# Optimization experiments

Measured on AMD Instinct MI355X. Metric: run time of the kernel, lower is better.

The kernel has to match this reference:

```python
import math
import jax, jax.numpy as jnp
from jax import lax
import numpy as np

D_MODEL = 2048
BATCH = 2
SEQ = 4096
DEPTH = 2
DEC_BATCH = 1
DEC_SEQ = 8192

GRID_W = 64
Q_BLOCK = 128
EPS = 1e-6
ROPE_THETA = 10000.0
NUM_BUCKETS = 32
MAX_DISTANCE = 128
A_HEADS = 8
A_QK_DIM = 64
A_V_DIM = 128
A_OUT = A_HEADS * A_V_DIM
B_Q_HEADS = 8
B_KV_HEADS = 2
B_GROUP = B_Q_HEADS // B_KV_HEADS
B_DIM = 128
B_OUT = B_Q_HEADS * B_DIM
C_HEADS = 8
C_Q_RANK = 512
C_KV_RANK = 256
C_NOPE = 128
C_ROPE = 64
C_V = 128
C_OUT = C_HEADS * C_V
N_BRANCH = 3
X_HEADS = 4
X_DIM = 128
MEM_TOKENS = 256
D_FF = -(-8 * D_MODEL // (3 * 256)) * 256
IN_SIZES = (A_HEADS * 2 * A_QK_DIM, A_HEADS * 2 * A_QK_DIM, A_OUT,
            B_Q_HEADS * B_DIM, B_KV_HEADS * B_DIM, B_KV_HEADS * B_DIM,
            C_Q_RANK, C_KV_RANK, C_ROPE, N_BRANCH * D_MODEL)
IN_COLS = sum(IN_SIZES)


F32 = jnp.float32


def rms_norm(x, g):
    xf = x.astype(F32)
    y = xf * lax.rsqrt(jnp.mean(xf * xf, axis=-1, keepdims=True) + EPS)
    return (y * g.astype(F32)).astype(x.dtype)


def rope(x, pos):
    d = x.shape[-1]
    inv = ROPE_THETA ** (-jnp.arange(0, d, 2, dtype=F32) / d)
    ang = pos.astype(F32)[:, None] * inv[None, :]
    cos, sin = jnp.cos(ang).astype(x.dtype), jnp.sin(ang).astype(x.dtype)
    x1, x2 = jnp.split(x, 2, axis=-1)
    return jnp.concatenate([x1 * cos - x2 * sin, x1 * sin + x2 * cos], axis=-1)


def axial_rope(x, row_pos, col_pos):
    half = x.shape[-1] // 2
    return jnp.concatenate([rope(x[..., :half], row_pos), rope(x[..., half:], col_pos)], axis=-1)


def t5_bucket(rel):
    nb = NUM_BUCKETS // 2
    max_exact = nb // 2
    ret = (rel > 0).astype(jnp.int32) * nb
    n = jnp.abs(rel)
    nf = jnp.maximum(n, 1).astype(F32)
    large = max_exact + (jnp.log(nf / max_exact) / math.log(MAX_DISTANCE / max_exact)
                         * (nb - max_exact)).astype(jnp.int32)
    large = jnp.minimum(large, nb - 1)
    return ret + jnp.where(n < max_exact, n, large)


def sweep_blocks(block_fn, seq_len):
    out = lax.map(block_fn, jnp.arange(seq_len // Q_BLOCK))
    nblk, b, h, qb, dv = out.shape
    return out.transpose(1, 0, 3, 2, 4).reshape(b, nblk * qb, h, dv)


def diff_attention(q1, q2, k1, k2, v, rel_bias, lam):
    S = q1.shape[2]
    scale = A_QK_DIM ** -0.5
    kpos = jnp.arange(S)
    table = rel_bias.T.astype(F32)

    def block(i):
        s0 = i * Q_BLOCK
        qa = lax.dynamic_slice_in_dim(q1, s0, Q_BLOCK, axis=2)
        qb = lax.dynamic_slice_in_dim(q2, s0, Q_BLOCK, axis=2)
        qpos = s0 + jnp.arange(Q_BLOCK)
        bias = table[:, t5_bucket(kpos[None, :] - qpos[:, None])]
        p1 = jax.nn.softmax(jnp.einsum('bhqd,bhkd->bhqk', qa, k1, preferred_element_type=F32) * scale + bias, axis=-1)
        p2 = jax.nn.softmax(jnp.einsum('bhqd,bhkd->bhqk', qb, k2, preferred_element_type=F32) * scale + bias, axis=-1)
        return jnp.einsum('bhqk,bhkd->bhqd', (p1 - lam * p2).astype(v.dtype), v)

    return sweep_blocks(block, S)


def gqa_attention(q, k, v):
    b, n, g, S, d = q.shape
    scale = d ** -0.5

    def block(i):
        qb = lax.dynamic_slice_in_dim(q, i * Q_BLOCK, Q_BLOCK, axis=3)
        s = jnp.einsum('bngqd,bnkd->bngqk', qb, k, preferred_element_type=F32) * scale
        p = jax.nn.softmax(s, axis=-1)
        o = jnp.einsum('bngqk,bnkd->bngqd', p.astype(v.dtype), v)
        return o.reshape(b, n * g, Q_BLOCK, d)

    return sweep_blocks(block, S)


def mla_attention(q_nope, q_rope, k_nope, k_rope, v):
    S = q_nope.shape[2]
    scale = (C_NOPE + C_ROPE) ** -0.5

    def block(i):
        s0 = i * Q_BLOCK
        qn = lax.dynamic_slice_in_dim(q_nope, s0, Q_BLOCK, axis=2)
        qr = lax.dynamic_slice_in_dim(q_rope, s0, Q_BLOCK, axis=2)
        s = (jnp.einsum('bhqd,bhkd->bhqk', qn, k_nope, preferred_element_type=F32)
             + jnp.einsum('bhqr,bkr->bhqk', qr, k_rope, preferred_element_type=F32)) * scale
        p = jax.nn.softmax(s, axis=-1)
        return jnp.einsum('bhqk,bhkd->bhqd', p.astype(v.dtype), v)

    return sweep_blocks(block, S)


def memory_attention(h, m, w_q, w_kv, w_out):
    b, S, _ = h.shape
    M = m.shape[1]
    q = (h @ w_q).reshape(b, S, X_HEADS, X_DIM)
    kv = (m @ w_kv).reshape(b, M, 2, X_HEADS, X_DIM)
    k, v = kv[:, :, 0], kv[:, :, 1]
    s = jnp.einsum('bqhd,bkhd->bhqk', q, k, preferred_element_type=F32) * X_DIM ** -0.5
    p = jax.nn.softmax(s, axis=-1)
    o = jnp.einsum('bhqk,bkhd->bqhd', p.astype(v.dtype), v).reshape(b, S, X_HEADS * X_DIM)
    return o @ w_out


def _trunk(x, mem, rel_bias, g_mix_pre, g_mix_post, w_in, lam_q1, lam_k1, lam_q2, lam_k2, g_a_out,
           g_b_q, g_b_k, g_c_q, g_c_kv, w_c_q_up, w_c_kv_up, w_br_a, w_br_b, w_br_c, w_mix_out,
           g_x_pre, g_x_post, g_mem, w_x_q, w_x_kv, w_x_out,
           g_ffn_pre, g_ffn_post, w_ffn_gate, w_ffn_up, w_ffn_down):
    b, S, _ = x.shape
    rows = S // GRID_W
    rr, cc = jnp.meshgrid(jnp.arange(rows), jnp.arange(GRID_W), indexing='ij')
    row_pos, col_pos = rr.reshape(-1), cc.reshape(-1)
    tok_pos = jnp.arange(S)
    split_points = [int(v) for v in np.cumsum(IN_SIZES)[:-1]]
    for l in range(DEPTH):
        h = rms_norm(x, g_mix_pre[l])
        z = h @ w_in[l]
        a_q, a_k, a_v, b_q, b_k, b_v, c_qa, c_kva, c_kr, gates = jnp.split(z, split_points, axis=-1)

        lam_init = 0.8 - 0.6 * math.exp(-0.3 * l)
        lam = (jnp.exp(jnp.sum(lam_q1[l].astype(F32) * lam_k1[l].astype(F32)))
               - jnp.exp(jnp.sum(lam_q2[l].astype(F32) * lam_k2[l].astype(F32))) + lam_init)
        qa = a_q.reshape(b, S, A_HEADS, 2, A_QK_DIM).transpose(3, 0, 2, 1, 4)
        ka = a_k.reshape(b, S, A_HEADS, 2, A_QK_DIM).transpose(3, 0, 2, 1, 4)
        va = a_v.reshape(b, S, A_HEADS, A_V_DIM).transpose(0, 2, 1, 3)
        oa = diff_attention(qa[0], qa[1], ka[0], ka[1], va, rel_bias, lam)
        oa = (rms_norm(oa, g_a_out[l]) * (1.0 - lam_init)).reshape(b, S, A_OUT)

        qb = rms_norm(b_q.reshape(b, S, B_Q_HEADS, B_DIM), g_b_q[l]).transpose(0, 2, 1, 3)
        kb = rms_norm(b_k.reshape(b, S, B_KV_HEADS, B_DIM), g_b_k[l]).transpose(0, 2, 1, 3)
        vb = b_v.reshape(b, S, B_KV_HEADS, B_DIM).transpose(0, 2, 1, 3)
        qb = axial_rope(qb, row_pos, col_pos)
        kb = axial_rope(kb, row_pos, col_pos)
        ob = gqa_attention(qb.reshape(b, B_KV_HEADS, B_GROUP, S, B_DIM), kb, vb).reshape(b, S, B_OUT)

        cq = (rms_norm(c_qa, g_c_q[l]) @ w_c_q_up[l]).reshape(b, S, C_HEADS, C_NOPE + C_ROPE).transpose(0, 2, 1, 3)
        q_nope, q_rope = cq[..., :C_NOPE], rope(cq[..., C_NOPE:], tok_pos)
        ckv = (rms_norm(c_kva, g_c_kv[l]) @ w_c_kv_up[l]).reshape(b, S, C_HEADS, C_NOPE + C_V).transpose(0, 2, 1, 3)
        k_nope, vc = ckv[..., :C_NOPE], ckv[..., C_NOPE:]
        k_rope = rope(c_kr, tok_pos)
        oc = mla_attention(q_nope, q_rope, k_nope, k_rope, vc).reshape(b, S, C_OUT)

        g = jax.nn.sigmoid(gates.astype(F32)).astype(x.dtype).reshape(b, S, N_BRANCH, D_MODEL)
        merged = (g[:, :, 0] * (oa @ w_br_a[l]) + g[:, :, 1] * (ob @ w_br_b[l])
                  + g[:, :, 2] * (oc @ w_br_c[l]))
        x = x + rms_norm(merged @ w_mix_out[l], g_mix_post[l])

        h = rms_norm(x, g_x_pre[l])
        xo = memory_attention(h, rms_norm(mem, g_mem[l]), w_x_q[l], w_x_kv[l], w_x_out[l])
        x = x + rms_norm(xo, g_x_post[l])

        h = rms_norm(x, g_ffn_pre[l])
        f = (jax.nn.silu(h @ w_ffn_gate[l]) * (h @ w_ffn_up[l])) @ w_ffn_down[l]
        x = x + rms_norm(f, g_ffn_post[l])
    return x


def setup_inputs(seed: int = 0) -> dict:
    key = jax.random.key(seed)
    ks = iter(jax.random.split(key, 40))

    def nrm(shape, scale):
        return jax.random.normal(next(ks), shape, F32) * scale

    def gain(shape):
        return 1.0 + 0.02 * jax.random.normal(next(ks), shape, F32)

    L, D = DEPTH, D_MODEL
    return {
        "x_prompt": nrm((BATCH, SEQ, D), 1.0),
        "x_sample": nrm((DEC_BATCH, DEC_SEQ, D), 1.0),
        "mem_prompt": nrm((BATCH, MEM_TOKENS, D), 1.0),
        "mem_sample": nrm((DEC_BATCH, MEM_TOKENS, D), 1.0),
        "rel_bias": nrm((NUM_BUCKETS, A_HEADS), 0.5),
        "g_mix_pre": gain((L, D)),
        "g_mix_post": gain((L, D)),
        "w_in": nrm((L, D, IN_COLS), D ** -0.5),
        "lam_q1": nrm((L, A_QK_DIM), 0.1),
        "lam_k1": nrm((L, A_QK_DIM), 0.1),
        "lam_q2": nrm((L, A_QK_DIM), 0.1),
        "lam_k2": nrm((L, A_QK_DIM), 0.1),
        "g_a_out": gain((L, A_V_DIM)),
        "g_b_q": gain((L, B_DIM)),
        "g_b_k": gain((L, B_DIM)),
        "g_c_q": gain((L, C_Q_RANK)),
        "g_c_kv": gain((L, C_KV_RANK)),
        "w_c_q_up": nrm((L, C_Q_RANK, C_HEADS * (C_NOPE + C_ROPE)), C_Q_RANK ** -0.5),
        "w_c_kv_up": nrm((L, C_KV_RANK, C_HEADS * (C_NOPE + C_V)), C_KV_RANK ** -0.5),
        "w_br_a": nrm((L, A_OUT, D), A_OUT ** -0.5),
        "w_br_b": nrm((L, B_OUT, D), B_OUT ** -0.5),
        "w_br_c": nrm((L, C_OUT, D), C_OUT ** -0.5),
        "w_mix_out": nrm((L, D, D), D ** -0.5),
        "g_x_pre": gain((L, D)),
        "g_x_post": gain((L, D)),
        "g_mem": gain((L, D)),
        "w_x_q": nrm((L, D, X_HEADS * X_DIM), D ** -0.5),
        "w_x_kv": nrm((L, D, 2 * X_HEADS * X_DIM), D ** -0.5),
        "w_x_out": nrm((L, X_HEADS * X_DIM, D), (X_HEADS * X_DIM) ** -0.5),
        "g_ffn_pre": gain((L, D)),
        "g_ffn_post": gain((L, D)),
        "w_ffn_gate": nrm((L, D, D_FF), D ** -0.5),
        "w_ffn_up": nrm((L, D, D_FF), D ** -0.5),
        "w_ffn_down": nrm((L, D_FF, D), D_FF ** -0.5),
    }


def reference(x_prompt, x_sample, mem_prompt, mem_sample, rel_bias, g_mix_pre, g_mix_post, w_in,
              lam_q1, lam_k1, lam_q2, lam_k2, g_a_out, g_b_q, g_b_k, g_c_q, g_c_kv, w_c_q_up, w_c_kv_up,
              w_br_a, w_br_b, w_br_c, w_mix_out, g_x_pre, g_x_post, g_mem, w_x_q, w_x_kv, w_x_out,
              g_ffn_pre, g_ffn_post, w_ffn_gate, w_ffn_up, w_ffn_down):
    weights = (rel_bias, g_mix_pre, g_mix_post, w_in, lam_q1, lam_k1, lam_q2, lam_k2, g_a_out,
               g_b_q, g_b_k, g_c_q, g_c_kv, w_c_q_up, w_c_kv_up, w_br_a, w_br_b, w_br_c, w_mix_out,
               g_x_pre, g_x_post, g_mem, w_x_q, w_x_kv, w_x_out,
               g_ffn_pre, g_ffn_post, w_ffn_gate, w_ffn_up, w_ffn_down)
    y_prompt = _trunk(x_prompt, mem_prompt, *weights)
    y_sample = _trunk(x_sample, mem_sample, *weights)
    return (y_prompt, y_sample)
```

## Files before the change

kernel.hip:

```cpp
#include <hip/hip_runtime.h>
#include <hip/hip_cooperative_groups.h>
#include <cstdio>
#include <cstdint>
#include <type_traits>
namespace cg = cooperative_groups;

#ifndef REP_MASK
#define REP_MASK 0
#endif
#ifndef ATT_DMA
#define ATT_DMA 1
#endif
#ifndef NQR_C
#define NQR_C 4
#endif
#ifndef PIPE2_MODES
#define PIPE2_MODES 0
#endif
#ifndef ONE_LAUNCH
#define ONE_LAUNCH 1
#endif

typedef unsigned short bf16_t;
typedef short bf16x8 __attribute__((ext_vector_type(8)));
typedef short s16x4 __attribute__((ext_vector_type(4)));
typedef float f32x2 __attribute__((ext_vector_type(2)));
typedef float f32x4 __attribute__((ext_vector_type(4)));
typedef float f32x16 __attribute__((ext_vector_type(16)));
typedef unsigned u32x2 __attribute__((ext_vector_type(2)));
typedef unsigned u32x4 __attribute__((ext_vector_type(4)));
#define LAS __attribute__((address_space(3)))
#define DI __device__ __forceinline__

constexpr int T = 16384, DM = 2048, LDZ = 11776, NIN = 11584, DFF = 5632, NLAYER = 2;
constexpr int ZC_AQ = 0, ZC_AK = 1024, ZC_AV = 2048, ZC_BQ = 3072, ZC_BK = 4096, ZC_BV = 4352, ZC_CQA = 4608, ZC_CKVA = 5120, ZC_CKR = 5376, ZC_G = 5440;
constexpr float EPS = 1e-6f, LOG2E = 1.4426950408889634f;
constexpr int NTHR = 512;
constexpr int LDS_BYTES = 152064 + 512;
constexpr int NOSIG = 0x7fffffff;

constexpr size_t W1_IN = 0;
constexpr size_t W1_CQ = W1_IN + (size_t)LDZ * 2048 * 2;
constexpr size_t W1_CKV = W1_CQ + (size_t)1536 * 512 * 2;
constexpr size_t W1_BR = W1_CKV + (size_t)2048 * 256 * 2;
constexpr size_t W1_MIX = W1_BR + (size_t)3 * 2048 * 1024 * 2;
constexpr size_t W1_XQ = W1_MIX + (size_t)2048 * 2048 * 2;
constexpr size_t W1_XKV = W1_XQ + (size_t)512 * 2048 * 2;
constexpr size_t W1_XOUT = W1_XKV + (size_t)1024 * 2048 * 2;
constexpr size_t W1_END = W1_XOUT + (size_t)2048 * 512 * 2;
constexpr size_t WS_Z = W1_END;
constexpr size_t WS_XQ = WS_Z, WS_XATT = WS_Z + (size_t)T * 512 * 2, WS_U = WS_Z;
constexpr size_t WS_H = WS_Z + (size_t)T * LDZ * 2;
constexpr size_t WS_O = WS_H + (size_t)T * 2048 * 2;
constexpr size_t WS_TMP = WS_O;
constexpr size_t W2_GU = WS_O + (size_t)T * 2048 * 2;
constexpr size_t W2_DN = W2_GU + (size_t)11264 * 2048 * 2;
constexpr size_t WS_CQ = WS_O + (size_t)T * 3072 * 2;
constexpr size_t WS_OEND = WS_CQ + (size_t)T * 1536 * 2;
static_assert(W2_DN + (size_t)2048 * 5632 * 2 <= WS_OEND, "W2 fits");
constexpr size_t WS_ROPE = WS_OEND;
constexpr size_t WS_MEMN = WS_ROPE + (size_t)8192 * 32 * 8;
constexpr size_t WS_MEMKV = WS_MEMN + (size_t)768 * 2048 * 2;
constexpr size_t WS_CTL = WS_MEMKV + (size_t)768 * 1024 * 2;
constexpr size_t WS_XB = WS_CTL + 256;
constexpr size_t WS_END = WS_XB + 16384;

struct KArgs { const float* in[34]; float* out; unsigned char* ws; };
struct Params {
    LAS const unsigned long long* t; int tid;
    DI unsigned long long ld(int i) const { const unsigned long long v = t[i]; const unsigned lo = __builtin_amdgcn_readfirstlane((unsigned)v), hi = __builtin_amdgcn_readfirstlane((unsigned)(v >> 32)); return ((unsigned long long)hi << 32) | lo; }
    DI void* gp(int i) const { return (void*)(__attribute__((address_space(1))) void*)ld(i); }
    DI const float* in(int i) const { return (const float*)gp(i); }
    DI float* out() const { return (float*)gp(34); }
    DI unsigned char* ws() const { return (unsigned char*)gp(35); }
};
constexpr int PTAB_OFF = 152064;

DI unsigned cvtpk(float lo, float hi) { unsigned r; asm volatile("v_cvt_pk_bf16_f32 %0, %1, %2" : "=v"(r) : "v"(lo), "v"(hi)); return r; }
DI float bf2f(unsigned short b) { return __uint_as_float(((unsigned)b) << 16); }
DI float bflo(unsigned w) { return __uint_as_float(w << 16); }
DI float bfhi(unsigned w) { return __uint_as_float(w & 0xffff0000u); }
DI unsigned short f2bf(float f) { return (unsigned short)(cvtpk(f, f) & 0xffffu); }
template <int M> DI float sx(float v) { return __int_as_float(__builtin_amdgcn_ds_swizzle(__float_as_int(v), (M << 10) | 0x1f)); }
DI float half_sum(float v) { v += sx<16>(v); v += sx<8>(v); v += sx<4>(v); v += sx<2>(v); v += sx<1>(v); return v; }
DI float wave_sum(float v) { v = half_sum(v); auto rr = __builtin_amdgcn_permlane32_swap(__float_as_uint(v), __float_as_uint(v), false, false); return __uint_as_float(rr[0]) + __uint_as_float(rr[1]); }
DI float fsigmoid(float x) { return __builtin_amdgcn_rcpf(1.f + __expf(-x)); }
DI int fresh_tid(const Params& P) { int t = P.tid; asm volatile("" : "+v"(t)); return t; }
DI const float* xin_row(const Params& P, int t) { return t < 8192 ? P.in(0) + (size_t)t * DM : P.in(1) + (size_t)(t - 8192) * DM; }

namespace pg8 {
constexpr int BM = 256, BK = 64, HALF = 128, HTB = HALF * BK * 2, STAGE_BYTES = 8 * HTB, NXCD = 8, WGM = 8;
DI int lds_byte(int r, int c) { const int st = (r >> 4) * 2 + (c >> 5), rr = r & 15, cc = c & 31, ob = rr * 64 + cc * 2; return st * 1024 + (ob ^ (((ob >> 9) & 1) << 5)); }
DI void stage_rc(int b, int& R, int& C) { const int st = b / 1024, sb = b % 1024, swz = sb ^ (((sb >> 9) & 1) << 5); R = (st >> 1) * 16 + swz / 64; C = (st & 1) * 32 + (swz % 64) / 2; }
DI int perm32(int rho) { const int n = rho >> 4, i = rho & 15; return 8 * (i >> 2) + 4 * n + (i & 3); }

struct Unit { int pm, pn, seg; };
struct Gemm { const bf16_t* A; const bf16_t* Bt; int M, N, K, lda, nseg; long segA, segB; };

struct Order {
    int nM, nN, nwg, G, c, nseg;
    DI void init(int M, int N, int nseg_, int G_, int c_) { nM = M / BM; nN = N / BM; nwg = nM * nN; G = G_; c = c_; nseg = nseg_; }
    DI bool next(int i, Unit& u) const {
        const int rd = i / nseg; u.seg = i - rd * nseg;
        const long L = (long)rd * G + c; if (L >= nwg) return false;
        int wgid = (int)L; { const int q = nwg / NXCD, r = nwg % NXCD, xcd = wgid % NXCD, off = wgid / NXCD; wgid = (xcd < r ? xcd * (q + 1) : r * (q + 1) + (xcd - r) * q) + off; }
        const int nig = WGM * nN, gid = wgid / nig, fm = gid * WGM, gsz = (nM - fm) < WGM ? (nM - fm) : WGM;
        u.pm = fm + ((wgid % nig) % gsz); u.pn = (wgid % nig) / gsz; return true;
    }
};

template <class Epi>
DI void gemm_phase(LAS unsigned char* lds, const Gemm g, const Order& S, const Epi& E, const int tid) {
    const int wid = __builtin_amdgcn_readfirstlane(tid >> 6), lane = tid & 63, wr = wid >> 2, wc = wid & 3, fr = lane & 15, fq = lane >> 4;
    const int K = g.K, nt = K / BK;
    unsigned voffA[2], voffB[2];
#pragma unroll
    for (int i = 0; i < 2; ++i) { int R, C; stage_rc(tid * 16 + i * 8192, R, C); const int Rb = (R & ~31) + perm32(R & 31);
        voffA[i] = (unsigned)(R * g.lda + C) * 2u; voffB[i] = (unsigned)(Rb * K + C) * 2u; }
// ... 657 lines not shown
#pragma unroll
        for (int i = 0; i < 8; ++i) { float* tp = tile + u0 * 4160 + (r + 8 * i) * 65 + cc; tp[0] = v[i][0]; tp[1] = v[i][1]; tp[2] = v[i][2]; tp[3] = v[i][3]; }
        __syncthreads();
#pragma unroll
        for (int u = 0; u < 4; ++u) {
            float x[8];
#pragma unroll
            for (int j = 0; j < 8; ++j) x[j] = tile[u * 4160 + (kc + j) * 65 + wn];
            const int n = n0 + u * 64 + wn; const int drow = mode == 0 ? n : ((n >> 7) * 256 + (mode == 2 ? 128 : 0) + (n & 127));
            u32x4 w; w.x = cvtpk(x[0], x[1]); w.y = cvtpk(x[2], x[3]); w.z = cvtpk(x[4], x[5]); w.w = cvtpk(x[6], x[7]);
            *(u32x4*)(dst + (size_t)drow * K + k0 + kc) = w;
        }
    }
}
DI void convert_jobs(const Params& P, int l, int jlo, int jhi, unsigned char* shm) {
    const int tid_ = fresh_tid(P);
    float* tile = (float*)shm; unsigned char* ws = P.ws();
#pragma nounroll
    for (int j = jlo; j < jhi; ++j) {
        int ii, K, N, Npad, mode = 0; size_t off;
        switch (j) {
        case 0: ii = 7; K = 2048; N = NIN; Npad = LDZ; off = W1_IN; break;
        case 1: ii = 17; K = 512; N = 1536; Npad = 1536; off = W1_CQ; break;
        case 2: ii = 18; K = 256; N = 2048; Npad = 2048; off = W1_CKV; break;
        case 3: ii = 19; K = 1024; N = 2048; Npad = 2048; off = W1_BR; break;
        case 4: ii = 20; K = 1024; N = 2048; Npad = 2048; off = W1_BR + (size_t)2048 * 1024 * 2; break;
        case 5: ii = 21; K = 1024; N = 2048; Npad = 2048; off = W1_BR + (size_t)2 * 2048 * 1024 * 2; break;
        case 6: ii = 22; K = 2048; N = 2048; Npad = 2048; off = W1_MIX; break;
        case 7: ii = 26; K = 2048; N = 512; Npad = 512; off = W1_XQ; break;
        case 8: ii = 27; K = 2048; N = 1024; Npad = 1024; off = W1_XKV; break;
        case 9: ii = 28; K = 512; N = 2048; Npad = 2048; off = W1_XOUT; break;
        case 10: ii = 31; K = 2048; N = DFF; Npad = DFF; off = W2_GU; mode = 1; break;
        case 11: ii = 32; K = 2048; N = DFF; Npad = DFF; off = W2_GU; mode = 2; break;
        default: ii = 33; K = DFF; N = 2048; Npad = 2048; off = W2_DN; break;
        }
        cvt_job(P.in(ii) + (size_t)l * K * N, K, N, Npad, (bf16_t*)(ws + off), mode, tile, tid_);
    }
}
DI void norm_rows(const Params& P, int nrows, int srcsel  , const float* g, bf16_t* dst) {
    const int tid_ = fresh_tid(P);
    const int wid = tid_ >> 6, lane = tid_ & 63;
    for (int t = blockIdx.x * 8 + wid; t < nrows; t += gridDim.x * 8) {
        const float* src = srcsel == 0 ? xin_row(P, t) : (t < 512 ? P.in(2) + (size_t)t * DM : P.in(3) + (size_t)(t - 512) * DM);
        f32x4 v[8]; float ss = 0.f;
#pragma unroll
        for (int j = 0; j < 8; ++j) { v[j] = *(const f32x4*)(src + j * 256 + lane * 4); ss += v[j][0] * v[j][0] + v[j][1] * v[j][1] + v[j][2] * v[j][2] + v[j][3] * v[j][3]; }
        ss = wave_sum(ss); const float rn = rsqrtf(ss * (1.f / 2048.f) + EPS);
#pragma unroll
        for (int j = 0; j < 8; ++j) { const f32x4 gg = *(const f32x4*)(g + j * 256 + lane * 4);
            u32x2 w; w.x = cvtpk(v[j][0] * rn * gg[0], v[j][1] * rn * gg[1]); w.y = cvtpk(v[j][2] * rn * gg[2], v[j][3] * rn * gg[3]);
            *(u32x2*)(dst + (size_t)t * DM + j * 256 + lane * 4) = w; }
    }
}
DI void norm_res(const Params& P, bool first, const bf16_t* tmp, const float* gpost, const float* gpre, bf16_t* h) {
    const int tid_ = fresh_tid(P);
    const int wid = tid_ >> 6, lane = tid_ & 63;
    for (int t = blockIdx.x * 8 + wid; t < T; t += gridDim.x * 8) {
        const float* xs = first ? xin_row(P, t) : P.out() + (size_t)t * DM; float* xd = P.out() + (size_t)t * DM;
        f32x4 y[8]; float ss = 0.f;
#pragma unroll
        for (int j = 0; j < 8; ++j) { const u32x2 w = *(const u32x2*)(tmp + (size_t)t * DM + j * 256 + lane * 4);
            y[j] = (f32x4){bflo(w.x), bfhi(w.x), bflo(w.y), bfhi(w.y)}; ss += y[j][0] * y[j][0] + y[j][1] * y[j][1] + y[j][2] * y[j][2] + y[j][3] * y[j][3]; }
        ss = wave_sum(ss); const float rn = rsqrtf(ss * (1.f / 2048.f) + EPS);
        float s2 = 0.f;
#pragma unroll
        for (int j = 0; j < 8; ++j) { const f32x4 gg = *(const f32x4*)(gpost + j * 256 + lane * 4); const f32x4 xv = *(const f32x4*)(xs + j * 256 + lane * 4);
#pragma unroll
            for (int q = 0; q < 4; ++q) { y[j][q] = xv[q] + y[j][q] * rn * gg[q]; s2 += y[j][q] * y[j][q]; }
            *(f32x4*)(xd + j * 256 + lane * 4) = y[j]; }
        if (gpre) { s2 = wave_sum(s2); const float r2 = rsqrtf(s2 * (1.f / 2048.f) + EPS);
#pragma unroll
            for (int j = 0; j < 8; ++j) { const f32x4 gg = *(const f32x4*)(gpre + j * 256 + lane * 4);
                u32x2 w; w.x = cvtpk(y[j][0] * r2 * gg[0], y[j][1] * r2 * gg[1]); w.y = cvtpk(y[j][2] * r2 * gg[2], y[j][3] * r2 * gg[3]);
                *(u32x2*)(h + (size_t)t * DM + j * 256 + lane * 4) = w; } }
    }
}
DI void prep_phase(const Params& P, int l) {
    const int tid_ = fresh_tid(P);
    const int wid = tid_ >> 6, lane = tid_ & 63, half = lane >> 5, j = lane & 31;
    bf16_t* z = (bf16_t*)(P.ws() + WS_Z); const f32x2* rope = (const f32x2*)(P.ws() + WS_ROPE);
    const float* gbq = P.in(13) + l * 128; const float* gbk = P.in(14) + l * 128; const float* gcq = P.in(15) + l * 512; const float* gckv = P.in(16) + l * 256;
    float gq[4], gk[4], gcqv[8], gckvv[4];
#pragma unroll
    for (int i = 0; i < 4; ++i) { gq[i] = gbq[4 * j + i]; gk[i] = gbk[4 * j + i]; gckvv[i] = gckv[lane * 4 + i]; }
#pragma unroll
    for (int q = 0; q < 8; ++q) gcqv[q] = gcq[lane * 8 + q];
    const bool isx2 = (j >> 3) & 1; const bool iscol = (j >> 4) & 1; const int fo = 4 * (j & 7);
    constexpr int NTK = 2;
    const int stride = gridDim.x * 8;
    for (int t0 = blockIdx.x * 8 + wid; t0 < T; t0 += NTK * stride) {
        u32x2 hv[NTK][5], wkv[NTK], wkr[NTK]; u32x4 wq[NTK]; f32x4 ca[NTK], cb[NTK], ka[NTK], kb2[NTK];
#pragma unroll
        for (int r = 0; r < NTK; ++r) { const int t = t0 + r * stride; const bf16_t* zr = z + (size_t)t * LDZ;
            const int s = t < 4096 ? t : (t < 8192 ? t - 4096 : t - 8192);
            const f32x4* rp = (const f32x4*)(rope + (size_t)(iscol ? (s & 63) : (s >> 6)) * 32 + fo); ca[r] = rp[0]; cb[r] = rp[1];
            const f32x4* kp = (const f32x4*)(rope + (size_t)s * 32 + fo); ka[r] = kp[0]; kb2[r] = kp[1];
#pragma unroll
            for (int it = 0; it < 5; ++it) { const int hh = it * 2 + half; const int base = hh < 8 ? ZC_BQ + hh * 128 : ZC_BK + (hh - 8) * 128;
                hv[r][it] = *(const u32x2*)(zr + base + 4 * j); }
            wq[r] = *(const u32x4*)(zr + ZC_CQA + lane * 8); wkv[r] = *(const u32x2*)(zr + ZC_CKVA + lane * 4);
            wkr[r] = *(const u32x2*)(zr + ZC_CKR + 4 * (lane & 15)); }
#pragma unroll
        for (int r = 0; r < NTK; ++r) { const int t = t0 + r * stride; bf16_t* zr = z + (size_t)t * LDZ;
            const float cs_c[4] = {ca[r][0], ca[r][2], cb[r][0], cb[r][2]}, cs_s[4] = {ca[r][1], ca[r][3], cb[r][1], cb[r][3]};
#pragma unroll
            for (int it = 0; it < 5; ++it) { const int hh = it * 2 + half; const int base = hh < 8 ? ZC_BQ + hh * 128 : ZC_BK + (hh - 8) * 128; const bool isq = hh < 8;
                float y[4] = {bflo(hv[r][it].x), bfhi(hv[r][it].x), bflo(hv[r][it].y), bfhi(hv[r][it].y)};
                float ss = half_sum(y[0] * y[0] + y[1] * y[1] + y[2] * y[2] + y[3] * y[3]); const float rn = rsqrtf(ss * (1.f / 128.f) + EPS);
                float o[4];
#pragma unroll
                for (int i = 0; i < 4; ++i) { y[i] *= rn * (isq ? gq[i] : gk[i]); const float pt = sx<8>(y[i]);
                    o[i] = isx2 ? fmaf(pt, cs_s[i], y[i] * cs_c[i]) : fmaf(-pt, cs_s[i], y[i] * cs_c[i]); }
                u32x2 w; w.x = cvtpk(o[0], o[1]); w.y = cvtpk(o[2], o[3]); *(u32x2*)(zr + base + 4 * j) = w; }
            { const u32x4 w = wq[r]; float x[8] = {bflo(w.x), bfhi(w.x), bflo(w.y), bfhi(w.y), bflo(w.z), bfhi(w.z), bflo(w.w), bfhi(w.w)};
              float ss = 0.f;
#pragma unroll
              for (int q = 0; q < 8; ++q) ss += x[q] * x[q];
              ss = wave_sum(ss); const float rn = rsqrtf(ss * (1.f / 512.f) + EPS);
#pragma unroll
              for (int q = 0; q < 8; ++q) x[q] *= rn * gcqv[q];
              u32x4 o; o.x = cvtpk(x[0], x[1]); o.y = cvtpk(x[2], x[3]); o.z = cvtpk(x[4], x[5]); o.w = cvtpk(x[6], x[7]); *(u32x4*)(zr + ZC_CQA + lane * 8) = o; }
            { const u32x2 w = wkv[r]; float x[4] = {bflo(w.x), bfhi(w.x), bflo(w.y), bfhi(w.y)};
              float ss = wave_sum(x[0] * x[0] + x[1] * x[1] + x[2] * x[2] + x[3] * x[3]); const float rn = rsqrtf(ss * (1.f / 256.f) + EPS);
#pragma unroll
              for (int q = 0; q < 4; ++q) x[q] *= rn * gckvv[q];
              u32x2 o; o.x = cvtpk(x[0], x[1]); o.y = cvtpk(x[2], x[3]); *(u32x2*)(zr + ZC_CKVA + lane * 4) = o; }
            {
              const float kc[4] = {ka[r][0], ka[r][2], kb2[r][0], kb2[r][2]}, ks[4] = {ka[r][1], ka[r][3], kb2[r][1], kb2[r][3]};
              const float y[4] = {bflo(wkr[r].x), bfhi(wkr[r].x), bflo(wkr[r].y), bfhi(wkr[r].y)}; float o[4];
#pragma unroll
              for (int i = 0; i < 4; ++i) { const float pt = sx<8>(y[i]); o[i] = isx2 ? fmaf(pt, ks[i], y[i] * kc[i]) : fmaf(-pt, ks[i], y[i] * kc[i]); }
              if (lane < 16) { u32x2 w; w.x = cvtpk(o[0], o[1]); w.y = cvtpk(o[2], o[3]); *(u32x2*)(zr + ZC_CKR + 4 * lane) = w; } }
        }
    }
}
DI int t5_bucket(int rel) {
    const int n = rel < 0 ? -rel : rel; int b;
    if (n < 8) b = n; else if (n < 12) b = 8; else if (n < 16) b = 9; else if (n < 23) b = 10; else if (n < 32) b = 11; else if (n < 46) b = 12; else if (n < 64) b = 13; else if (n < 91) b = 14; else b = 15;
    return (rel > 0 ? 16 : 0) + b;
}
DI void init_phase(const Params& P, unsigned char* shm) {
    const int tid_ = fresh_tid(P);
    unsigned char* ws = P.ws();
    if (blockIdx.x == 0) {
        int* ctl = (int*)(ws + WS_CTL);
        if (tid_ < 16) ctl[tid_] = 0;
        { unsigned* xbw = (unsigned*)(ws + WS_XB); for (int i = tid_; i < 3456; i += NTHR) xbw[i] = 0u; }
        if (tid_ >= 64 && tid_ < 128) { const int i = tid_ - 64;
            for (int l = 0; l < NLAYER; ++l) {
                const float s1 = wave_sum(P.in(8)[l * 64 + i] * P.in(9)[l * 64 + i]), s2 = wave_sum(P.in(10)[l * 64 + i] * P.in(11)[l * 64 + i]);
                const float lam_init = l == 0 ? 0.2f : 0.35550907f;
                if (i == 0) ((float*)(ctl + 16))[l] = __expf(s1) - __expf(s2) + lam_init; } }
    }
    f32x2* rope = (f32x2*)(ws + WS_ROPE);
    for (int idx = blockIdx.x * NTHR + tid_; idx < 8192 * 32; idx += gridDim.x * NTHR) {
        const int pos = idx >> 5, i = idx & 31;
        const float inv = __builtin_amdgcn_exp2f(-(float)i * 0.41524101186092029f);
        const float ang = (float)pos * inv;
        const float kk = rintf(ang * 0.15915494309189535f);
        float rr = fmaf(-kk, 6.28125f, ang); rr = fmaf(-kk, 0.0019353071795864769f, rr);
        const float rev = rr * 0.15915494309189535f;
        rope[idx] = (f32x2){__builtin_amdgcn_cosf(rev), __builtin_amdgcn_sinf(rev)};
    }
}

template <int TYPE>
DI void attn_phase(const Params& P, int l, unsigned char* shm, const int rep, const bool cross = false) {
    const int tid_ = fresh_tid(P);
    unsigned char* ws = P.ws(); int* ctl = (int*)(ws + WS_CTL);
    bf16_t* z = (bf16_t*)(ws + WS_Z); bf16_t* ckv = (bf16_t*)(ws + WS_H); bf16_t* cq = (bf16_t*)(ws + WS_CQ); bf16_t* o = (bf16_t*)(ws + WS_O);
    int* sidx = (int*)(shm + ATT_IDX); float* tab = (float*)(shm + ATT_TAB);
    for (;;) {
        __syncthreads();
        if (tid_ == 0) *sidx = atomicAdd(ctl + (l * 4 + (cross ? 3 : TYPE)) * 2 + rep, 1);
        __syncthreads();
        const int idx = *sidx;
        if (idx >= (cross ? 256 : 512)) break;
        const bool sample = idx < 256; const int w = idx & 255, head = w >> 5, qbl = w & 31;
        const int t0 = (sample ? 32 + qbl : qbl) * 256;
        const int seqstart = sample ? 8192 : (qbl < 16 ? 0 : 4096), seqlen = sample ? 8192 : 4096;
        AttnArgs a; a.tid = tid_; a.qpos0 = t0 - seqstart; a.seq = seqlen; a.tab = tab; a.rope = nullptr; a.K2 = nullptr; a.ldk2 = 0; a.map = 0; a.lam = 0.f; a.ga = nullptr; a.oscale = 1.f;
        if constexpr (TYPE == 0) {
            const float lam_init = l == 0 ? 0.2f : 0.35550907f;
            a.lam = ((const float*)(ctl + 16))[l]; a.ga = P.in(12) + l * 128; a.oscale = 1.f - lam_init;
            const float* rb = P.in(4);
// ... 60 lines not shown
DI void xcd_barrier(unsigned* bar, volatile LAS unsigned* st) {
    asm volatile("s_waitcnt vmcnt(0)" ::: "memory");
    __syncthreads();
    if (threadIdx.x == 0) {
        const unsigned x = xb_xcc_id();
        __builtin_amdgcn_s_waitcnt(0);
        unsigned nloc = st[0], nx = st[1];
        if (nloc == 0u) { xcd_complete(bar, x, nloc, nx); st[0] = nloc; st[1] = nx; }
        const unsigned old = xb_add(&bar[XB_XSUB(x)], 1u);
        const unsigned gen = old / nloc;
        if (old + 1u == (gen + 1u) * nloc) {
            __builtin_amdgcn_fence(__ATOMIC_RELEASE, "agent");
            asm volatile("s_waitcnt vmcnt(0)" ::: "memory");
            const unsigned og = xb_add(&bar[XB_TOP], 1u);
            const unsigned tg = og / nx;
            if (og + 1u == (tg + 1u) * nx) xb_add(&bar[XB_TOPGEN], 1u);
            else XB_SPIN(xb_ld(&bar[XB_TOPGEN]) == tg, bar);
            __builtin_amdgcn_fence(__ATOMIC_ACQUIRE, "agent");
            xb_add(&bar[XB_XGEN(x)], 1u);
            asm volatile("s_waitcnt vmcnt(0)" ::: "memory");
        } else {
            XB_SPIN(xb_ld(&bar[XB_XGEN(x)]) == gen, bar);
            __builtin_amdgcn_fence(__ATOMIC_ACQUIRE, "agent");
            asm volatile("s_waitcnt vmcnt(0)" ::: "memory");
        }
    }
    __syncthreads();
}

DI void gbar(unsigned* bar, unsigned target) {
    asm volatile("s_waitcnt vmcnt(0)" ::: "memory");
    __syncthreads();
    if (threadIdx.x == 0) {
        __builtin_amdgcn_fence(__ATOMIC_RELEASE, "agent");
        asm volatile("s_waitcnt vmcnt(0)" ::: "memory");
        __hip_atomic_fetch_add(bar, 1u, __ATOMIC_RELAXED, __HIP_MEMORY_SCOPE_AGENT);
        while (__hip_atomic_load(bar, __ATOMIC_RELAXED, __HIP_MEMORY_SCOPE_AGENT) < target) __builtin_amdgcn_s_sleep(1);
        __builtin_amdgcn_fence(__ATOMIC_ACQUIRE, "agent");
        asm volatile("s_waitcnt vmcnt(0)" ::: "memory");
    }
    __syncthreads();
}

constexpr int NPH = 1 + 16 * NLAYER;
DI void run_phase(const Params& P, int ph, unsigned char* shm, const int rep) {
    unsigned char* ws = P.ws();
    bf16_t* z = (bf16_t*)(ws + WS_Z); bf16_t* h = (bf16_t*)(ws + WS_H); bf16_t* tmp = (bf16_t*)(ws + WS_TMP);
    const int l = ph == 0 ? 0 : (ph - 1) / 16, s = ph == 0 ? -1 : (ph - 1) % 16;
    const bool more = l + 1 < NLAYER;
    if (s == -1) init_phase(P, shm);
    if (s == 8 || s == 12 || s == 15) {
        const int gi_post = s == 8 ? 6 : (s == 12 ? 24 : 30), gi_pre = s == 8 ? 23 : (s == 12 ? 29 : 5);
        const bool has_pre = s != 15 || more;
        norm_res(P, s == 8 && l == 0, tmp, P.in(gi_post) + l * DM, has_pre ? P.in(gi_pre) + (s == 15 ? l + 1 : l) * DM : nullptr, h);
    }
    { int jlo = 0, jhi = 0, lw = l;
      if (s == -1) { jhi = 10; } else if (s == 8) { jlo = 10; jhi = 13; } else if (s == 15 && more) { jhi = 10; lw = l + 1; }
      if (jhi > jlo) convert_jobs(P, lw, jlo, jhi, shm); }
    if (s == -1) norm_rows(P, T, 0, P.in(5), h);
    if (s == -1 || (s == 15 && more)) norm_rows(P, 768, 1, P.in(25) + (s == -1 ? 0 : l + 1) * DM, (bf16_t*)(ws + WS_MEMN));
    if (s == 1) prep_phase(P, l);
    { const int ng = (s == 0 || s == 2) ? 2 : ((s == 6 || s == 7 || s == 9 || s == 11 || s == 13 || s == 14) ? 1 : 0);
#pragma nounroll
      for (int gi = 0; gi < ng; ++gi) {
          unsigned char* w = P.ws();
          bf16_t* zz = (bf16_t*)(w + WS_Z); bf16_t* hh = (bf16_t*)(w + WS_H); bf16_t* tt = (bf16_t*)(w + WS_TMP);
          GD d; gd_set(d, hh, DM, (const bf16_t*)(w + W1_MIX), T, DM, DM, tt, DM);
          switch (s * 2 + gi) {
          case 0: gd_set(d, hh, DM, (const bf16_t*)(w + W1_IN), T, LDZ, DM, zz, LDZ, 0, ZC_G); break;
          case 1: gd_set(d, (const bf16_t*)(w + WS_MEMN), DM, (const bf16_t*)(w + W1_XKV), 768, 1024, DM, (bf16_t*)(w + WS_MEMKV), 1024); d.coff = (int)gridDim.x / 2; break;
          case 4: gd_set(d, zz + ZC_CQA, LDZ, (const bf16_t*)(w + W1_CQ), T, 1536, 512, (bf16_t*)(w + WS_CQ), 1536); break;
          case 5: gd_set(d, zz + ZC_CKVA, LDZ, (const bf16_t*)(w + W1_CKV), T, 2048, 256, hh, 2048); break;
          case 12: gd_set(d, (const bf16_t*)(w + WS_O), 3072, (const bf16_t*)(w + W1_BR), T, DM, 1024, hh, DM, 2); d.nseg = 3; d.segA = 1024; d.segB = (long)2048 * 1024; d.Z = zz; break;
          case 18: gd_set(d, hh, DM, (const bf16_t*)(w + W1_XQ), T, 512, DM, (bf16_t*)(w + WS_XQ), 512); break;
          case 22: gd_set(d, (const bf16_t*)(w + WS_XATT), 512, (const bf16_t*)(w + W1_XOUT), T, DM, 512, tt, DM); break;
          case 26: gd_set(d, hh, DM, (const bf16_t*)(w + W2_GU), T, 2 * DFF, DM, (bf16_t*)(w + WS_U), DFF, 1); break;
          case 28: gd_set(d, (const bf16_t*)(w + WS_U), DFF, (const bf16_t*)(w + W2_DN), T, DM, DFF, tt, DM); break;
          default: break;
          }
          run_gemm(fresh_tid(P), shm, d); }
    }
    if (s == 3) attn_phase<0>(P, l, shm, rep);
    if (s == 3) attn_phase<1>(P, l, shm, rep);
    if (s == 3 || s == 10) attn_phase<2>(P, l, shm, rep, s == 10);
}

__global__ __launch_bounds__(NTHR, 2) void mega(KArgs A, int ph_lo, int ph_hi) {
    extern __shared__ __attribute__((aligned(16))) unsigned char shm[];
    cg::grid_group grid = cg::this_grid();
    { LAS unsigned long long* pt = (LAS unsigned long long*)(shm + PTAB_OFF);
#pragma unroll
      for (int i = 0; i < 34; ++i) if (threadIdx.x == i) pt[i] = (unsigned long long)A.in[i];
      if (threadIdx.x == 34) pt[34] = (unsigned long long)A.out;
      if (threadIdx.x == 35) pt[35] = (unsigned long long)A.ws;
      if (threadIdx.x == 36) { ((LAS unsigned*)(shm + PTAB_OFF + 384))[0] = 0u; ((LAS unsigned*)(shm + PTAB_OFF + 384))[1] = 0u; }
      __syncthreads(); }
    Params P; P.t = (LAS const unsigned long long*)(shm + PTAB_OFF);
    volatile LAS unsigned* xst = (volatile LAS unsigned*)(shm + PTAB_OFF + 384);
    const int wave_s = __builtin_amdgcn_readfirstlane((int)(threadIdx.x >> 6));
    int nbar = 0;
    for (int ph = ph_lo; ph < ph_hi; ++ph) {
        if (ph > 0 && (((ph - 1) % 16) == 4 || ((ph - 1) % 16) == 5)) continue;
        const int nrep = (REP_MASK != 0 && ph > 0 && ((REP_MASK >> ((ph - 1) % 16)) & 1)) ? 2 : 1;
        for (int rep = 0; rep < nrep; ++rep) {
            if (ph > ph_lo || rep > 0) { unsigned* xbw = (unsigned*)(P.ws() + WS_XB); if (nbar == 0) { grid.sync(); xcd_post(xbw); } else xcd_barrier(xbw, xst); ++nbar; }
            { int l_; asm volatile("v_mbcnt_lo_u32_b32 %0, -1, 0\n\tv_mbcnt_hi_u32_b32 %0, -1, %0" : "=v"(l_)); P.tid = wave_s * 64 + l_; }
            run_phase(P, ph, shm, rep);
// ... 29 lines not shown
```

Measured before the change: 9.239 ms.

## Keep residual stream in bf16 workspace and rewrite prep rotary indexing

The residual stream between sublayers is now stored as bf16 in a new workspace buffer. Only the final sublayer writes the fp32 output, so intermediate residual reads and writes move half the bytes. The prep phase also changes its lane-to-element mapping: each lane now handles strided scalar elements instead of 4-wide vectors, and the rotary pair swizzle is replaced by direct half-split pairs. Rounding the residual to bf16 at every sublayer adds precision loss, and the scalar bf16 loads and stores in prep may be less efficient.

```diff
diff --git a/kernel.hip b/kernel.hip
--- a/kernel.hip
+++ b/kernel.hip
@@ -63,7 +63,9 @@
 constexpr size_t WS_MEMKV = WS_MEMN + (size_t)768 * 2048 * 2;
 constexpr size_t WS_CTL = WS_MEMKV + (size_t)768 * 1024 * 2;
 constexpr size_t WS_XB = WS_CTL + 256;
-constexpr size_t WS_END = WS_XB + 16384;
+constexpr size_t WS_X16 = WS_XB + 16384;
+constexpr size_t WS_END = WS_X16 + (size_t)T * 2048 * 2;
+static_assert(WS_END <= (size_t)4 * 2 * 2048 * 11584 * 4, "workspace budget: 4 x the largest input (w_in)");
 
 struct KArgs { const float* in[34]; float* out; unsigned char* ws; };
 struct Params {
@@ -827,22 +829,34 @@
             *(u32x2*)(dst + (size_t)t * DM + j * 256 + lane * 4) = w; }
     }
 }
-DI void norm_res(const Params& P, bool first, const bf16_t* tmp, const float* gpost, const float* gpre, bf16_t* h) {
+DI void norm_res(const Params& P, bool src_in, bool dst_out, const bf16_t* tmp, const float* gpost, const float* gpre, bf16_t* h) {
     const int tid_ = fresh_tid(P);
     const int wid = tid_ >> 6, lane = tid_ & 63;
+    bf16_t* x16 = (bf16_t*)(P.ws() + WS_X16);
     for (int t = blockIdx.x * 8 + wid; t < T; t += gridDim.x * 8) {
-        const float* xs = first ? xin_row(P, t) : P.out() + (size_t)t * DM; float* xd = P.out() + (size_t)t * DM;
         f32x4 y[8]; float ss = 0.f;
 #pragma unroll
         for (int j = 0; j < 8; ++j) { const u32x2 w = *(const u32x2*)(tmp + (size_t)t * DM + j * 256 + lane * 4);
             y[j] = (f32x4){bflo(w.x), bfhi(w.x), bflo(w.y), bfhi(w.y)}; ss += y[j][0] * y[j][0] + y[j][1] * y[j][1] + y[j][2] * y[j][2] + y[j][3] * y[j][3]; }
+        f32x4 xv[8];
+        if (src_in) { const float* xs = xin_row(P, t);
+#pragma unroll
+            for (int j = 0; j < 8; ++j) xv[j] = *(const f32x4*)(xs + j * 256 + lane * 4);
+        } else {
+#pragma unroll
+            for (int j = 0; j < 8; ++j) { const u32x2 w = *(const u32x2*)(x16 + (size_t)t * DM + j * 256 + lane * 4); xv[j] = (f32x4){bflo(w.x), bfhi(w.x), bflo(w.y), bfhi(w.y)}; } }
         ss = wave_sum(ss); const float rn = rsqrtf(ss * (1.f / 2048.f) + EPS);
         float s2 = 0.f;
 #pragma unroll
-        for (int j = 0; j < 8; ++j) { const f32x4 gg = *(const f32x4*)(gpost + j * 256 + lane * 4); const f32x4 xv = *(const f32x4*)(xs + j * 256 + lane * 4);
-#pragma unroll
-            for (int q = 0; q < 4; ++q) { y[j][q] = xv[q] + y[j][q] * rn * gg[q]; s2 += y[j][q] * y[j][q]; }
-            *(f32x4*)(xd + j * 256 + lane * 4) = y[j]; }
+        for (int j = 0; j < 8; ++j) { const f32x4 gg = *(const f32x4*)(gpost + j * 256 + lane * 4);
+#pragma unroll
+            for (int q = 0; q < 4; ++q) { y[j][q] = xv[j][q] + y[j][q] * rn * gg[q]; s2 += y[j][q] * y[j][q]; } }
+        if (dst_out) { float* xd = P.out() + (size_t)t * DM;
+#pragma unroll
+            for (int j = 0; j < 8; ++j) *(f32x4*)(xd + j * 256 + lane * 4) = y[j];
+        } else {
+#pragma unroll
+            for (int j = 0; j < 8; ++j) { u32x2 w; w.x = cvtpk(y[j][0], y[j][1]); w.y = cvtpk(y[j][2], y[j][3]); *(u32x2*)(x16 + (size_t)t * DM + j * 256 + lane * 4) = w; } }
         if (gpre) { s2 = wave_sum(s2); const float r2 = rsqrtf(s2 * (1.f / 2048.f) + EPS);
 #pragma unroll
             for (int j = 0; j < 8; ++j) { const f32x4 gg = *(const f32x4*)(gpre + j * 256 + lane * 4);
@@ -857,36 +871,32 @@
     const float* gbq = P.in(13) + l * 128; const float* gbk = P.in(14) + l * 128; const float* gcq = P.in(15) + l * 512; const float* gckv = P.in(16) + l * 256;
     float gq[4], gk[4], gcqv[8], gckvv[4];
 #pragma unroll
-    for (int i = 0; i < 4; ++i) { gq[i] = gbq[4 * j + i]; gk[i] = gbk[4 * j + i]; gckvv[i] = gckv[lane * 4 + i]; }
+    for (int i = 0; i < 4; ++i) { gq[i] = gbq[j + 32 * i]; gk[i] = gbk[j + 32 * i]; gckvv[i] = gckv[lane * 4 + i]; }
 #pragma unroll
     for (int q = 0; q < 8; ++q) gcqv[q] = gcq[lane * 8 + q];
-    const bool isx2 = (j >> 3) & 1; const bool iscol = (j >> 4) & 1; const int fo = 4 * (j & 7);
     constexpr int NTK = 2;
     const int stride = gridDim.x * 8;
     for (int t0 = blockIdx.x * 8 + wid; t0 < T; t0 += NTK * stride) {
-        u32x2 hv[NTK][5], wkv[NTK], wkr[NTK]; u32x4 wq[NTK]; f32x4 ca[NTK], cb[NTK], ka[NTK], kb2[NTK];
+        unsigned hv[NTK][5][4], kr1[NTK], kr2[NTK]; u32x4 wq[NTK]; u32x2 wkv[NTK]; f32x2 cr[NTK], cc[NTK], ct[NTK];
 #pragma unroll
         for (int r = 0; r < NTK; ++r) { const int t = t0 + r * stride; const bf16_t* zr = z + (size_t)t * LDZ;
             const int s = t < 4096 ? t : (t < 8192 ? t - 4096 : t - 8192);
-            const f32x4* rp = (const f32x4*)(rope + (size_t)(iscol ? (s & 63) : (s >> 6)) * 32 + fo); ca[r] = rp[0]; cb[r] = rp[1];
-            const f32x4* kp = (const f32x4*)(rope + (size_t)s * 32 + fo); ka[r] = kp[0]; kb2[r] = kp[1];
+            cr[r] = rope[(s >> 6) * 32 + j]; cc[r] = rope[(s & 63) * 32 + j]; ct[r] = rope[s * 32 + j];
 #pragma unroll
             for (int it = 0; it < 5; ++it) { const int hh = it * 2 + half; const int base = hh < 8 ? ZC_BQ + hh * 128 : ZC_BK + (hh - 8) * 128;
-                hv[r][it] = *(const u32x2*)(zr + base + 4 * j); }
+#pragma unroll
+                for (int i = 0; i < 4; ++i) hv[r][it][i] = zr[base + j + 32 * i]; }
             wq[r] = *(const u32x4*)(zr + ZC_CQA + lane * 8); wkv[r] = *(const u32x2*)(zr + ZC_CKVA + lane * 4);
-            wkr[r] = *(const u32x2*)(zr + ZC_CKR + 4 * (lane & 15)); }
+            kr1[r] = zr[ZC_CKR + j]; kr2[r] = zr[ZC_CKR + 32 + j]; }
 #pragma unroll
         for (int r = 0; r < NTK; ++r) { const int t = t0 + r * stride; bf16_t* zr = z + (size_t)t * LDZ;
-            const float cs_c[4] = {ca[r][0], ca[r][2], cb[r][0], cb[r][2]}, cs_s[4] = {ca[r][1], ca[r][3], cb[r][1], cb[r][3]};
 #pragma unroll
             for (int it = 0; it < 5; ++it) { const int hh = it * 2 + half; const int base = hh < 8 ? ZC_BQ + hh * 128 : ZC_BK + (hh - 8) * 128; const bool isq = hh < 8;
-                float y[4] = {bflo(hv[r][it].x), bfhi(hv[r][it].x), bflo(hv[r][it].y), bfhi(hv[r][it].y)};
-                float ss = half_sum(y[0] * y[0] + y[1] * y[1] + y[2] * y[2] + y[3] * y[3]); const float rn = rsqrtf(ss * (1.f / 128.f) + EPS);
-                float o[4];
-#pragma unroll
-                for (int i = 0; i < 4; ++i) { y[i] *= rn * (isq ? gq[i] : gk[i]); const float pt = sx<8>(y[i]);
-                    o[i] = isx2 ? fmaf(pt, cs_s[i], y[i] * cs_c[i]) : fmaf(-pt, cs_s[i], y[i] * cs_c[i]); }
-                u32x2 w; w.x = cvtpk(o[0], o[1]); w.y = cvtpk(o[2], o[3]); *(u32x2*)(zr + base + 4 * j) = w; }
+                float v0 = bf2f((unsigned short)hv[r][it][0]), v1 = bf2f((unsigned short)hv[r][it][1]), v2 = bf2f((unsigned short)hv[r][it][2]), v3 = bf2f((unsigned short)hv[r][it][3]);
+                float ss = half_sum(v0 * v0 + v1 * v1 + v2 * v2 + v3 * v3); const float rn = rsqrtf(ss * (1.f / 128.f) + EPS);
+                v0 *= rn * (isq ? gq[0] : gk[0]); v1 *= rn * (isq ? gq[1] : gk[1]); v2 *= rn * (isq ? gq[2] : gk[2]); v3 *= rn * (isq ? gq[3] : gk[3]);
+                zr[base + j] = f2bf(v0 * cr[r].x - v1 * cr[r].y); zr[base + 32 + j] = f2bf(v0 * cr[r].y + v1 * cr[r].x);
+                zr[base + 64 + j] = f2bf(v2 * cc[r].x - v3 * cc[r].y); zr[base + 96 + j] = f2bf(v2 * cc[r].y + v3 * cc[r].x); }
             { const u32x4 w = wq[r]; float x[8] = {bflo(w.x), bfhi(w.x), bflo(w.y), bfhi(w.y), bflo(w.z), bfhi(w.z), bflo(w.w), bfhi(w.w)};
               float ss = 0.f;
 #pragma unroll
@@ -900,12 +910,8 @@
 #pragma unroll
               for (int q = 0; q < 4; ++q) x[q] *= rn * gckvv[q];
               u32x2 o; o.x = cvtpk(x[0], x[1]); o.y = cvtpk(x[2], x[3]); *(u32x2*)(zr + ZC_CKVA + lane * 4) = o; }
-            {
-              const float kc[4] = {ka[r][0], ka[r][2], kb2[r][0], kb2[r][2]}, ks[4] = {ka[r][1], ka[r][3], kb2[r][1], kb2[r][3]};
-              const float y[4] = {bflo(wkr[r].x), bfhi(wkr[r].x), bflo(wkr[r].y), bfhi(wkr[r].y)}; float o[4];
-#pragma unroll
-              for (int i = 0; i < 4; ++i) { const float pt = sx<8>(y[i]); o[i] = isx2 ? fmaf(pt, ks[i], y[i] * kc[i]) : fmaf(-pt, ks[i], y[i] * kc[i]); }
-              if (lane < 16) { u32x2 w; w.x = cvtpk(o[0], o[1]); w.y = cvtpk(o[2], o[3]); *(u32x2*)(zr + ZC_CKR + 4 * lane) = w; } }
+            if (half == 0) { const float x1 = bf2f((unsigned short)kr1[r]), x2 = bf2f((unsigned short)kr2[r]);
+                zr[ZC_CKR + j] = f2bf(x1 * ct[r].x - x2 * ct[r].y); zr[ZC_CKR + 32 + j] = f2bf(x1 * ct[r].y + x2 * ct[r].x); }
         }
     }
 }
@@ -1072,7 +1078,7 @@
     if (s == 8 || s == 12 || s == 15) {
         const int gi_post = s == 8 ? 6 : (s == 12 ? 24 : 30), gi_pre = s == 8 ? 23 : (s == 12 ? 29 : 5);
         const bool has_pre = s != 15 || more;
-        norm_res(P, s == 8 && l == 0, tmp, P.in(gi_post) + l * DM, has_pre ? P.in(gi_pre) + (s == 15 ? l + 1 : l) * DM : nullptr, h);
+        norm_res(P, s == 8 && l == 0, s == 15 && !more, tmp, P.in(gi_post) + l * DM, has_pre ? P.in(gi_pre) + (s == 15 ? l + 1 : l) * DM : nullptr, h);
     }
     { int jlo = 0, jhi = 0, lw = l;
       if (s == -1) { jhi = 10; } else if (s == 8) { jlo = 10; jhi = 13; } else if (s == 15 && more) { jhi = 10; lw = l + 1; }
```

New measurement: 9.082 ms. About the same (-1.7%).
